# Kernel optimization log

Measured on AMD Instinct MI355X. Metric: run time of the kernel, lower is better.

## Reference

```python
"""Hybrid bidirectional encoder layer with parallel head groups (Hymba-style).

Each layer:
  mixing sub-layer (sandwich RMSNorm): one combined input projection whose columns are
  partitioned into [q | k | v] for 2-D neighbourhood attention heads (NATTEN style,
  learned 2-D relative position bias) and [x | gate] for a bidirectional RG-LRU
  (Griffin recurrent block: centred width-4 depthwise conv, forward + backward RG-LRU
  scans with separate gate / decay parameters, summed, times GeLU gate). Each group's
  output is RMS-normalised, concatenated and sent through one output projection.
  channel sub-layer (sandwich RMSNorm): dense SwiGLU FFN.
  per-layer input embedding (Gemma-3n style): p[i] projected to D_MODEL, gated by a
  sigmoid of the (normalised) residual stream, RMS-normalised, added to the residual.

Inputs:  x (BATCH, SEQ, D_MODEL), p (DEPTH, BATCH, SEQ, 256), per-layer weights stacked
         on a leading DEPTH axis.
Output:  (BATCH, SEQ, D_MODEL).
"""
import jax, jax.numpy as jnp
from jax import lax

D_MODEL = 2048
BATCH = 4
SEQ = 8192
DEPTH = 1

GRID_W = 64
D_ATTN = D_MODEL // 2
HEAD_DIM = 128
N_ATTN_HEADS = D_ATTN // HEAD_DIM
WIN_R = 8
WIN_C = 16
D_REC = D_MODEL - D_ATTN
REC_BLOCKS = 8
REC_BLOCK_W = D_REC // REC_BLOCKS
CONV_W = 4
C_RG = 8.0
D_IN_PROJ = 3 * D_ATTN + 2 * D_REC
D_FF = -(-8 * D_MODEL // (3 * 256)) * 256
D_PLE = 256
EPS = 1e-6
NEG_INF = -1e9


def rms_norm(x, g):
    x32 = x.astype(jnp.float32)
    y = x32 * lax.rsqrt(jnp.mean(x32 * x32, axis=-1, keepdims=True) + EPS)
    return (y * g.astype(jnp.float32)).astype(x.dtype)


def neighborhood_attention(q, k, v, rpb):
    """q, k, v: (B, S, H, Dh); rpb: (H, 2*WIN_R-1, 2*WIN_C-1). Returns (B, S, H*Dh)."""
    B, S, H, Dh = q.shape
    rows = S // GRID_W
    kr = min(WIN_R, rows)
    cols = jnp.arange(GRID_W)
    cstart = jnp.clip(cols - WIN_C // 2, 0, GRID_W - WIN_C)
    col_ok = (cols[None, :] >= cstart[:, None]) & (cols[None, :] < cstart[:, None] + WIN_C)
    dc_idx = jnp.clip(cols[None, :] - cols[:, None] + WIN_C - 1, 0, 2 * WIN_C - 2)
    bias_col = jnp.where(col_ok[None, None], rpb.astype(jnp.float32)[:, :, dc_idx], NEG_INF)
    scale = HEAD_DIM ** -0.5
    qg = (q * scale).reshape(B, rows, GRID_W, H, Dh)
    kg = k.reshape(B, rows, GRID_W, H, Dh)
    vg = v.reshape(B, rows, GRID_W, H, Dh)

    def row_block(r):
        rstart = jnp.clip(r - kr // 2, 0, rows - kr)
        q_r = lax.dynamic_index_in_dim(qg, r, axis=1, keepdims=False)
        k_r = lax.dynamic_slice_in_dim(kg, rstart, kr, axis=1)
        v_r = lax.dynamic_slice_in_dim(vg, rstart, kr, axis=1)
        dr_idx = rstart + jnp.arange(kr) - r + WIN_R - 1
        bias = jnp.take(bias_col, dr_idx, axis=1)
        s = jnp.einsum('bqhd,bkwhd->bhkqw', q_r, k_r,
                       preferred_element_type=jnp.float32) + bias
        pr = jax.nn.softmax(s, axis=(2, 4)).astype(v.dtype)
        return jnp.einsum('bhkqw,bkwhd->bqhd', pr, v_r)

    out = lax.map(row_block, jnp.arange(rows))
    return out.transpose(1, 0, 2, 3, 4).reshape(B, S, H * Dh)


def linear_scan(a, b):
    """h_t = a_t * h_{t-1} + b_t along axis 1, h_{-1} = 0."""
    def combine(l, r):
        return (l[0] * r[0], r[0] * l[1] + r[1])
    return lax.associative_scan(combine, (a, b), axis=1)[1]


def rglru_bidirectional(xr, conv_w, conv_b, w_a, b_a, w_i, b_i, lam):
    """xr: (B, S, D_REC); conv_w (CONV_W, D_REC); gate weights (2, NB, BW, BW); lam (2, D_REC)."""
    B, S, _ = xr.shape
    left = CONV_W // 2
    xp = jnp.pad(xr, ((0, 0), (left, CONV_W - 1 - left), (0, 0)))
    xc = conv_b + xp[:, 0:S] * conv_w[0]
    for j in range(1, CONV_W):
        xc = xc + xp[:, j:j + S] * conv_w[j]
    xb = xc.reshape(B, S, REC_BLOCKS, REC_BLOCK_W)
    r_gate = jax.nn.sigmoid(
        jnp.einsum('bsnc,zncd->zbsnd', xb, w_a).reshape(2, B, S, D_REC) + b_a[:, None, None, :])
    i_gate = jax.nn.sigmoid(
        jnp.einsum('bsnc,zncd->zbsnd', xb, w_i).reshape(2, B, S, D_REC) + b_i[:, None, None, :])
    log_a = -C_RG * r_gate.astype(jnp.float32) * jax.nn.softplus(-lam.astype(jnp.float32))[:, None, None, :]
    a = jnp.exp(log_a)
    bterm = jnp.sqrt(-jnp.expm1(2.0 * log_a)) * i_gate.astype(jnp.float32) * xc.astype(jnp.float32)[None]
    h_fwd = linear_scan(a[0], bterm[0])
    h_bwd = jnp.flip(linear_scan(jnp.flip(a[1], axis=1), jnp.flip(bterm[1], axis=1)), axis=1)
    return (h_fwd + h_bwd).astype(xr.dtype)


def setup_inputs(seed: int = 0) -> dict:
    key = jax.random.key(seed)
    ks = jax.random.split(key, 32)
    f32 = jnp.float32

    def nrm(k, shape, scale):
        return jax.random.normal(k, shape, f32) * scale

    def gain(k, n):
        return 1.0 + 0.02 * jax.random.normal(k, (DEPTH, n), f32)

    u = jax.random.uniform(ks[10], (DEPTH, 2, D_REC), f32, minval=0.9, maxval=0.999)
    a0 = u ** (1.0 / C_RG)
    lam = jnp.log(a0) - jnp.log1p(-a0)
    return {
        "x": nrm(ks[0], (BATCH, SEQ, D_MODEL), 1.0),
        "p": nrm(ks[1], (DEPTH, BATCH, SEQ, D_PLE), 1.0),
        "g_mix_pre": gain(ks[2], D_MODEL),
        "w_in": nrm(ks[3], (DEPTH, D_MODEL, D_IN_PROJ), D_MODEL ** -0.5),
        "rpb": nrm(ks[4], (DEPTH, N_ATTN_HEADS, 2 * WIN_R - 1, 2 * WIN_C - 1), 0.02),
        "conv_w": nrm(ks[5], (DEPTH, CONV_W, D_REC), CONV_W ** -0.5),
        "conv_b": nrm(ks[6], (DEPTH, D_REC), 0.01),
        "w_rg_a": nrm(ks[7], (DEPTH, 2, REC_BLOCKS, REC_BLOCK_W, REC_BLOCK_W), REC_BLOCK_W ** -0.5),
        "b_rg_a": nrm(ks[8], (DEPTH, 2, D_REC), 0.01),
        "w_rg_i": nrm(ks[9], (DEPTH, 2, REC_BLOCKS, REC_BLOCK_W, REC_BLOCK_W), REC_BLOCK_W ** -0.5),
        "b_rg_i": nrm(ks[11], (DEPTH, 2, D_REC), 0.01),
        "lam": lam,
        "g_attn_out": gain(ks[12], D_ATTN),
        "g_rec_out": gain(ks[13], D_REC),
        "w_out": nrm(ks[14], (DEPTH, D_ATTN + D_REC, D_MODEL), (D_ATTN + D_REC) ** -0.5),
        "g_mix_post": gain(ks[15], D_MODEL),
        "g_ffn_pre": gain(ks[16], D_MODEL),
        "w_ffn_gate": nrm(ks[17], (DEPTH, D_MODEL, D_FF), D_MODEL ** -0.5),
        "w_ffn_up": nrm(ks[18], (DEPTH, D_MODEL, D_FF), D_MODEL ** -0.5),
        "w_ffn_down": nrm(ks[19], (DEPTH, D_FF, D_MODEL), D_FF ** -0.5),
        "g_ffn_post": gain(ks[20], D_MODEL),
        "g_ple_pre": gain(ks[21], D_MODEL),
        "w_ple_gate": nrm(ks[22], (DEPTH, D_MODEL, D_MODEL), D_MODEL ** -0.5),
        "w_ple_proj": nrm(ks[23], (DEPTH, D_PLE, D_MODEL), D_PLE ** -0.5),
        "g_ple_post": gain(ks[24], D_MODEL),
    }


def reference(x, p, g_mix_pre, w_in, rpb, conv_w, conv_b, w_rg_a, b_rg_a, w_rg_i, b_rg_i,
              lam, g_attn_out, g_rec_out, w_out, g_mix_post, g_ffn_pre, w_ffn_gate,
              w_ffn_up, w_ffn_down, g_ffn_post, g_ple_pre, w_ple_gate, w_ple_proj, g_ple_post):
    B, S, _ = x.shape
    h = x
    for i in range(DEPTH):
        hn = rms_norm(h, g_mix_pre[i])
        u = hn @ w_in[i]
        q, k, v, xr, yg = jnp.split(
            u, [D_ATTN, 2 * D_ATTN, 3 * D_ATTN, 3 * D_ATTN + D_REC], axis=-1)
        attn = neighborhood_attention(
            q.reshape(B, S, N_ATTN_HEADS, HEAD_DIM),
            k.reshape(B, S, N_ATTN_HEADS, HEAD_DIM),
            v.reshape(B, S, N_ATTN_HEADS, HEAD_DIM), rpb[i])
        rec = rglru_bidirectional(xr, conv_w[i], conv_b[i], w_rg_a[i], b_rg_a[i],
                                  w_rg_i[i], b_rg_i[i], lam[i]) * jax.nn.gelu(yg)
        mixed = jnp.concatenate(
            [rms_norm(attn, g_attn_out[i]), rms_norm(rec, g_rec_out[i])], axis=-1) @ w_out[i]
        h = h + rms_norm(mixed, g_mix_post[i])
        fn = rms_norm(h, g_ffn_pre[i])
        ff = (jax.nn.silu(fn @ w_ffn_gate[i]) * (fn @ w_ffn_up[i])) @ w_ffn_down[i]
        h = h + rms_norm(ff, g_ffn_post[i])
        gate = jax.nn.sigmoid(rms_norm(h, g_ple_pre[i]) @ w_ple_gate[i])
        ple = p[i] @ w_ple_proj[i]
        h = h + rms_norm(gate * ple, g_ple_post[i])
    return h
```

## Files before the change

kernel.hip:

```cpp
#include <hip/hip_runtime.h>
#include <hip/hip_cooperative_groups.h>
#include <cstdio>
namespace cg = cooperative_groups;

#ifndef MK_ONE_LAUNCH
#define MK_ONE_LAUNCH 1
#endif
#ifndef PH_MASK
#define PH_MASK 0xFFF
#endif
#define PH_ON(k) ((PH_MASK >> (k)) & 1)
#ifndef NAIVE_ATTN
#define NAIVE_ATTN 0
#endif

#define LAS __attribute__((address_space(3)))
typedef unsigned short bf16_t;
typedef short bf16x8 __attribute__((ext_vector_type(8)));
typedef short s16x4 __attribute__((ext_vector_type(4)));
typedef float f32x4 __attribute__((ext_vector_type(4)));
typedef float f32x2 __attribute__((ext_vector_type(2)));
typedef unsigned u32x4 __attribute__((ext_vector_type(4)));
typedef unsigned u32x2 __attribute__((ext_vector_type(2)));

constexpr int MTOK = 32768, DM = 2048, DIN = 5120, DATT = 1024, DREC = 1024, DFF = 5632, DPLE = 256, SEQ = 8192;
constexpr float EPS = 1e-6f;
constexpr int NPH = 12;
constexpr int LDS_BYTES = 147456;

constexpr size_t MiB = 1u << 20;
constexpr size_t WS_U = 0;
constexpr size_t WS_A2 = 320 * MiB;
constexpr size_t WS_ACT = 0;
constexpr size_t WS_XN = 448 * MiB;
constexpr size_t WS_Y = 576 * MiB;
constexpr size_t WS_PLE = 704 * MiB;
constexpr size_t WS_PB = 832 * MiB;
constexpr size_t WS_WIN = 848 * MiB;
constexpr size_t WS_WOUT = 868 * MiB;
constexpr size_t WS_WGU = 876 * MiB;
constexpr size_t WS_WD = 920 * MiB;
constexpr size_t WS_WPG = 942 * MiB;
constexpr size_t WS_WPP = 950 * MiB;
constexpr size_t WS_WG = 951 * MiB;
constexpr size_t WS_PART = 952 * MiB;
constexpr size_t WS_PATT = 956 * MiB;
constexpr size_t WS_PREC = 957 * MiB;
constexpr size_t WS_SUM = 958 * MiB;

struct Args {
    const float* in[25];
    float* out;
    unsigned char* ws;
    int ph_lo, ph_hi;
};

__device__ __forceinline__ unsigned cvt_pk_bf16(float lo, float hi) { unsigned r; asm volatile("v_cvt_pk_bf16_f32 %0, %1, %2" : "=v"(r) : "v"(lo), "v"(hi)); return r; }
__device__ __forceinline__ float bf_lo(unsigned w) { return __uint_as_float(w << 16); }
__device__ __forceinline__ float bf_hi(unsigned w) { return __uint_as_float(w & 0xffff0000u); }
__device__ __forceinline__ float bf1(unsigned short h) { return __uint_as_float(((unsigned)h) << 16); }
__device__ __forceinline__ float wave_sum(float v) {
#pragma unroll
    for (int o = 1; o < 64; o <<= 1) v += __shfl_xor(v, o);
    return v;
}
__device__ __forceinline__ float fast_sigmoid(float x) { return __builtin_amdgcn_rcpf(1.0f + __expf(-x)); }

namespace pg8 {
constexpr int BM = 256, BK = 64, HALF = 128, HTB = HALF * BK * 2, STAGE_BYTES = 8 * HTB, NXCD = 8, WGM = 8;
__host__ __device__ __forceinline__ int lds_byte(int r, int c) { const int st = (r >> 4) * 2 + (c >> 5), rr = r & 15, cc = c & 31, ob = rr * 64 + cc * 2; return st * 1024 + (ob ^ (((ob >> 9) & 1) << 5)); }
__host__ __device__ __forceinline__ void stage_rc(int b, int& R, int& C) { const int st = b / 1024, sb = b % 1024, swz = sb ^ (((sb >> 9) & 1) << 5); R = (st >> 1) * 16 + swz / 64; C = (st & 1) * 32 + (swz % 64) / 2; }
__host__ __device__ __forceinline__ int perm32(int rho) { const int n = rho >> 4, i = rho & 15; return 8 * (i >> 2) + 4 * n + (i & 3); }
struct Unit { int pm, pn; };
struct Gemm { const bf16_t* A; const bf16_t* Bt; int M, N, K; };
struct StaticOrder {
    int nM, nN, nwg, G, c;
    __device__ void init(int M, int N, int G_, int c_) { nM = M / BM; nN = N / BM; nwg = nM * nN; G = G_; c = c_; }
    __device__ bool next(int i, Unit& u) const {
        const long L = (long)i * G + c; if (L >= nwg) return false;
        int wgid = (int)L; { const int q = nwg / NXCD, r = nwg % NXCD, xcd = wgid % NXCD, off = wgid / NXCD; wgid = (xcd < r ? xcd * (q + 1) : r * (q + 1) + (xcd - r) * q) + off; }
        const int nig = WGM * nN, gid = wgid / nig, fm = gid * WGM, gsz = (nM - fm) < WGM ? (nM - fm) : WGM;
        u.pm = fm + ((wgid % nig) % gsz); u.pn = (wgid % nig) / gsz; return true;
    }
};

struct EpiStore {
    static constexpr bool PERM = true;
    bf16_t* O; int ldc;
    __device__ __forceinline__ void operator()(const f32x4 (&acc)[2][2][4][2], const Unit& u, int wr, int wc, int fr, int fq) const {
        const int row0 = u.pm * BM + wr * 64 + fr, col0 = u.pn * BM + wc * 32 + 8 * fq;
#pragma unroll
        for (int ai = 0; ai < 2; ++ai)
#pragma unroll
            for (int m = 0; m < 4; ++m) { bf16_t* rowp = O + (size_t)(row0 + ai * HALF + m * 16) * ldc + col0;
#pragma unroll
                for (int bj = 0; bj < 2; ++bj) { const f32x4 v0 = acc[ai][bj][m][0], v1 = acc[ai][bj][m][1];
                    u32x4 w; w.x = cvt_pk_bf16(v0[0], v0[1]); w.y = cvt_pk_bf16(v0[2], v0[3]); w.z = cvt_pk_bf16(v1[0], v1[1]); w.w = cvt_pk_bf16(v1[2], v1[3]);
                    *(u32x4*)(rowp + bj * HALF) = w; } }
    }
};
struct EpiStoreSS {
    static constexpr bool PERM = true;
    bf16_t* O; int ldc; float* part;
    __device__ __forceinline__ void operator()(const f32x4 (&acc)[2][2][4][2], const Unit& u, int wr, int wc, int fr, int fq) const {
        const int row0 = u.pm * BM + wr * 64 + fr, col0 = u.pn * BM + wc * 32 + 8 * fq;
#pragma unroll
        for (int ai = 0; ai < 2; ++ai)
#pragma unroll
            for (int m = 0; m < 4; ++m) { const int row = row0 + ai * HALF + m * 16; bf16_t* rowp = O + (size_t)row * ldc + col0; float s = 0.f;
#pragma unroll
                for (int bj = 0; bj < 2; ++bj) { const f32x4 v0 = acc[ai][bj][m][0], v1 = acc[ai][bj][m][1];
                    s += (v0[0] * v0[0] + v0[1] * v0[1]) + (v0[2] * v0[2] + v0[3] * v0[3]) + (v1[0] * v1[0] + v1[1] * v1[1]) + (v1[2] * v1[2] + v1[3] * v1[3]);
                    u32x4 w; w.x = cvt_pk_bf16(v0[0], v0[1]); w.y = cvt_pk_bf16(v0[2], v0[3]); w.z = cvt_pk_bf16(v1[0], v1[1]); w.w = cvt_pk_bf16(v1[2], v1[3]);
                    *(u32x4*)(rowp + bj * HALF) = w; }
                s += __shfl_xor(s, 16); s += __shfl_xor(s, 32);
                if (fq == 0) part[(size_t)row * 32 + u.pn * 4 + wc] = s; }
    }
};
struct EpiSwiglu {
    static constexpr bool PERM = true;
    bf16_t* O; int ldc;
    __device__ __forceinline__ void operator()(const f32x4 (&acc)[2][2][4][2], const Unit& u, int wr, int wc, int fr, int fq) const {
        const int row0 = u.pm * BM + wr * 64 + fr, col0 = u.pn * HALF + wc * 32 + 8 * fq;
#pragma unroll
        for (int ai = 0; ai < 2; ++ai)
#pragma unroll
            for (int m = 0; m < 4; ++m) { bf16_t* rowp = O + (size_t)(row0 + ai * HALF + m * 16) * ldc + col0;
                float v[8];
#pragma unroll
                for (int n = 0; n < 2; ++n)
#pragma unroll
                    for (int j = 0; j < 4; ++j) { const float g = acc[ai][0][m][n][j], up = acc[ai][1][m][n][j]; v[n * 4 + j] = g * fast_sigmoid(g) * up; }
                u32x4 w; w.x = cvt_pk_bf16(v[0], v[1]); w.y = cvt_pk_bf16(v[2], v[3]); w.z = cvt_pk_bf16(v[4], v[5]); w.w = cvt_pk_bf16(v[6], v[7]);
                *(u32x4*)rowp = w; }
    }
};
struct EpiPleGate {
    static constexpr bool PERM = true;
    bf16_t* O; int ldc; const bf16_t* ple; float* part;
    __device__ __forceinline__ void operator()(const f32x4 (&acc)[2][2][4][2], const Unit& u, int wr, int wc, int fr, int fq) const {
        const int row0 = u.pm * BM + wr * 64 + fr, col0 = u.pn * BM + wc * 32 + 8 * fq;
#pragma unroll
        for (int ai = 0; ai < 2; ++ai)
#pragma unroll
            for (int m = 0; m < 4; ++m) { const int row = row0 + ai * HALF + m * 16; const size_t off = (size_t)row * ldc + col0; float s = 0.f;
#pragma unroll
                for (int bj = 0; bj < 2; ++bj) { const u32x4 pl = *(const u32x4*)(ple + off + bj * HALF);
                    const f32x4 a0 = acc[ai][bj][m][0], a1 = acc[ai][bj][m][1]; float v[8];
                    v[0] = fast_sigmoid(a0[0]) * bf_lo(pl.x); v[1] = fast_sigmoid(a0[1]) * bf_hi(pl.x); v[2] = fast_sigmoid(a0[2]) * bf_lo(pl.y); v[3] = fast_sigmoid(a0[3]) * bf_hi(pl.y);
                    v[4] = fast_sigmoid(a1[0]) * bf_lo(pl.z); v[5] = fast_sigmoid(a1[1]) * bf_hi(pl.z); v[6] = fast_sigmoid(a1[2]) * bf_lo(pl.w); v[7] = fast_sigmoid(a1[3]) * bf_hi(pl.w);
#pragma unroll
                    for (int j = 0; j < 8; ++j) s += v[j] * v[j];
                    u32x4 w; w.x = cvt_pk_bf16(v[0], v[1]); w.y = cvt_pk_bf16(v[2], v[3]); w.z = cvt_pk_bf16(v[4], v[5]); w.w = cvt_pk_bf16(v[6], v[7]);
                    *(u32x4*)(O + off + bj * HALF) = w; }
                s += __shfl_xor(s, 16); s += __shfl_xor(s, 32);
                if (fq == 0) part[(size_t)row * 32 + u.pn * 4 + wc] = s; }
    }
};

template <class Epi, class Sched>
__device__ __forceinline__ void gemm_phase(LAS unsigned char* lds, const Gemm g, const Sched& S, const Epi& E) {
    const int tid = threadIdx.x, wid = __builtin_amdgcn_readfirstlane(tid >> 6), lane = tid & 63, wr = wid >> 2, wc = wid & 3, fr = lane & 15, fq = lane >> 4;
    const int K = g.K, nt = K / BK;
    unsigned voffA[2], voffB[2];
#pragma unroll
    for (int i = 0; i < 2; ++i) { int R, C; stage_rc(tid * 16 + i * 8192, R, C); const int Rb = Epi::PERM ? ((R & ~31) + perm32(R & 31)) : R;
        voffA[i] = (unsigned)(R * K + C) * 2u; voffB[i] = (unsigned)(Rb * K + C) * 2u; }
    const size_t kstep = (size_t)(BK * 2);
    const size_t hstep = (size_t)HALF * K * 2;
    const size_t tstep = 2 * hstep;
    const unsigned ldsw = (unsigned)wid * 1024u;
    const int aoff = lds_byte(wr * 64 + fr, fq * 8), boff = lds_byte(wc * 32 + fr, fq * 8);
#define PG8_SA(b, h) (((b) * 2 + (h)) * HTB)
#define PG8_SB(b, h) ((4 + (b) * 2 + (h)) * HTB)
#define PG8_STAGE(bufoff, gbase, voff) do { _Pragma("unroll") for (int _i = 0; _i < 2; ++_i) \
        __builtin_amdgcn_global_load_lds((const unsigned*)((const char*)(gbase) + (voff)[_i]), (LAS unsigned*)(lds + (bufoff) + ldsw + _i * 8192), 16, 0, 0); } while (0)
#define PG8_LDA(dst, b, h) do { _Pragma("unroll") for (int m = 0; m < 4; ++m) _Pragma("unroll") for (int k = 0; k < 2; ++k) dst[m][k] = *(const LAS bf16x8*)(lds + PG8_SA(b, h) + aoff + m * 2048 + k * 1024); } while (0)
#define PG8_LDB(dst, b, h) do { _Pragma("unroll") for (int n = 0; n < 2; ++n) _Pragma("unroll") for (int k = 0; k < 2; ++k) dst[n][k] = *(const LAS bf16x8*)(lds + PG8_SB(b, h) + boff + n * 2048 + k * 1024); } while (0)
#define PG8_MMA(ai, bj, At, Bt) do { __builtin_amdgcn_s_setprio(1); _Pragma("unroll") for (int m = 0; m < 4; ++m) _Pragma("unroll") for (int n = 0; n < 2; ++n) _Pragma("unroll") for (int k = 0; k < 2; ++k) \
        acc[ai][bj][m][n] = __builtin_amdgcn_mfma_f32_16x16x32_bf16(Bt[n][k], At[m][k], acc[ai][bj][m][n], 0, 0, 0); __builtin_amdgcn_s_setprio(0); } while (0)
#define PG8_WAIT_V(n) asm volatile("s_waitcnt vmcnt(" #n ")" ::: "memory")
#define PG8_WAIT_L(n) asm volatile("s_waitcnt lgkmcnt(" #n ")" ::: "memory")
#define PG8_BAR __builtin_amdgcn_s_barrier()
#define PG8_SCHED __builtin_amdgcn_sched_barrier(0)
    Unit cur, nxt; int ui = 0;
    if (!S.next(0, cur)) return;
    f32x4 acc[2][2][4][2];
#pragma unroll
    for (int a = 0; a < 2; ++a)
#pragma unroll
        for (int b = 0; b < 2; ++b)
#pragma unroll
            for (int m = 0; m < 4; ++m)
#pragma unroll
                for (int n = 0; n < 2; ++n) acc[a][b][m][n] = (f32x4){0.f, 0.f, 0.f, 0.f};
    bf16x8 At[4][2], B0[2][2], B1[2][2];
    const char* cA = (const char*)g.A + (size_t)cur.pm * tstep; const char* cB = (const char*)g.Bt + (size_t)cur.pn * tstep;
    PG8_STAGE(PG8_SB(0, 0), cB, voffB); PG8_STAGE(PG8_SA(0, 0), cA, voffA); PG8_STAGE(PG8_SB(0, 1), cB + hstep, voffB); PG8_STAGE(PG8_SA(0, 1), cA + hstep, voffA);
    if (wr == 1) PG8_BAR;
    PG8_WAIT_V(4); PG8_BAR;
    PG8_STAGE(PG8_SB(1, 0), cB + kstep, voffB); PG8_STAGE(PG8_SA(1, 0), cA + kstep, voffA); PG8_STAGE(PG8_SB(1, 1), cB + hstep + kstep, voffB);
// ... 1 lines not shown
    for (;;) {
        const bool has_next = S.next(ui + 1, nxt);
        const char* nA = has_next ? (const char*)g.A + (size_t)nxt.pm * tstep : cA; const char* nB = has_next ? (const char*)g.Bt + (size_t)nxt.pn * tstep : cB;
        for (int t = 0; t < nt; t += 2) {
            const bool last = (t == nt - 2);
            const char* a1 = cA + (size_t)(t + 1) * kstep;
            const char* a2 = last ? nA : cA + (size_t)(t + 2) * kstep; const char* b2 = last ? nB : cB + (size_t)(t + 2) * kstep;
            const char* a3 = a2 + kstep; const char* b3 = b2 + kstep;
            PG8_LDB(B0, 0, 0); PG8_SCHED; PG8_LDA(At, 0, 0); PG8_STAGE(PG8_SA(1, 1), a1 + hstep, voffA);
            PG8_WAIT_L(8); PG8_BAR; PG8_WAIT_L(0); PG8_MMA(0, 0, At, B0); PG8_BAR; PG8_SCHED;
            PG8_LDB(B1, 0, 1); PG8_STAGE(PG8_SB(0, 0), b2, voffB);
            PG8_BAR; PG8_WAIT_L(0); PG8_MMA(0, 1, At, B1); PG8_BAR;
            PG8_LDA(At, 0, 1); PG8_STAGE(PG8_SA(0, 0), a2, voffA);
            PG8_BAR; PG8_WAIT_L(0); PG8_MMA(1, 0, At, B0); PG8_BAR; PG8_SCHED;
            PG8_STAGE(PG8_SB(0, 1), b2 + hstep, voffB);
            PG8_WAIT_V(6); PG8_BAR; PG8_MMA(1, 1, At, B1); PG8_BAR;
            PG8_LDB(B0, 1, 0); PG8_SCHED; PG8_LDA(At, 1, 0); PG8_STAGE(PG8_SA(0, 1), a2 + hstep, voffA);
            PG8_WAIT_L(8); PG8_BAR; PG8_WAIT_L(0); PG8_MMA(0, 0, At, B0); PG8_BAR; PG8_SCHED;
            PG8_LDB(B1, 1, 1); PG8_STAGE(PG8_SB(1, 0), b3, voffB);
            PG8_BAR; PG8_WAIT_L(0); PG8_MMA(0, 1, At, B1); PG8_BAR;
            PG8_LDA(At, 1, 1); PG8_STAGE(PG8_SA(1, 0), a3, voffA);
            PG8_BAR; PG8_WAIT_L(0); PG8_MMA(1, 0, At, B0); PG8_BAR; PG8_SCHED;
            PG8_STAGE(PG8_SB(1, 1), b3 + hstep, voffB);
            PG8_WAIT_V(6); PG8_BAR; PG8_MMA(1, 1, At, B1); PG8_BAR;
        }
        E(acc, cur, wr, wc, fr, fq);
        if (!has_next) break;
#pragma unroll
        for (int a = 0; a < 2; ++a)
#pragma unroll
            for (int b = 0; b < 2; ++b)
#pragma unroll
                for (int m = 0; m < 4; ++m)
#pragma unroll
                    for (int n = 0; n < 2; ++n) acc[a][b][m][n] = (f32x4){0.f, 0.f, 0.f, 0.f};
        cur = nxt; cA = nA; cB = nB; ++ui;
    }
    PG8_WAIT_V(0);
    if (wr == 0) PG8_BAR;
    PG8_BAR;
#undef PG8_SA
#undef PG8_SB
#undef PG8_STAGE
#undef PG8_LDA
#undef PG8_LDB
#undef PG8_MMA
#undef PG8_WAIT_V
#undef PG8_WAIT_L
#undef PG8_BAR
#undef PG8_SCHED
}
}

__device__ __forceinline__ void p0_transpose_item(const float* W, int N, bf16_t* WT, int ldk, int k0, int n0, long dst_row0, LAS float* scr, int lane) {
#pragma unroll 8
    for (int i = 0; i < 32; ++i) { const int kk = 2 * i + (lane >> 5); scr[kk * 33 + (lane & 31)] = W[(size_t)(k0 + kk) * N + n0 + (lane & 31)]; }
    asm volatile("s_waitcnt lgkmcnt(0)" ::: "memory");
    const int c = lane & 7;
#pragma unroll
    for (int j = 0; j < 4; ++j) { const int n = (lane >> 3) + 8 * j; const LAS float* s = scr + (8 * c) * 33 + n;
        u32x4 o; o.x = cvt_pk_bf16(s[0 * 33], s[1 * 33]); o.y = cvt_pk_bf16(s[2 * 33], s[3 * 33]); o.z = cvt_pk_bf16(s[4 * 33], s[5 * 33]); o.w = cvt_pk_bf16(s[6 * 33], s[7 * 33]);
        *(u32x4*)(WT + (size_t)(dst_row0 + n) * ldk + k0 + 8 * c) = o; }
    asm volatile("s_waitcnt lgkmcnt(0)" ::: "memory");
}

__device__ __forceinline__ void p0_phase(const Args& a, LAS unsigned char* lds, int tid, int wid, int lane) {
    unsigned char* ws = a.ws;
    LAS float* scr = (LAS float*)(lds + wid * 16384);
    const int gw = blockIdx.x * 8 + wid, NGW = gridDim.x * 8;
    constexpr int I_IN = 32 * 160, I_OUT = 32 * 64, I_G = 32 * 176, I_U = I_G, I_D = 88 * 64, I_PG = 32 * 64, I_PP = 4 * 64, I_RG = 32 * 8;
    constexpr int NITEMS = I_IN + I_OUT + I_G + I_U + I_D + I_PG + I_PP + I_RG;
    for (int it = gw; it < NITEMS; it += NGW) {
        int r = it;
        if (r < I_IN) { const int kb = r / 160, nb = r % 160; p0_transpose_item(a.in[3], DIN, (bf16_t*)(ws + WS_WIN), DM, kb * 64, nb * 32, nb * 32, scr, lane); continue; } r -= I_IN;
        if (r < I_OUT) { const int kb = r / 64, nb = r % 64; p0_transpose_item(a.in[14], DM, (bf16_t*)(ws + WS_WOUT), DM, kb * 64, nb * 32, nb * 32, scr, lane); continue; } r -= I_OUT;
        if (r < I_G) { const int kb = r / 176, nb = r % 176, n0 = nb * 32; p0_transpose_item(a.in[17], DFF, (bf16_t*)(ws + WS_WGU), DM, kb * 64, n0, (n0 >> 7) * 256 + (n0 & 127), scr, lane); continue; } r -= I_G;
        if (r < I_U) { const int kb = r / 176, nb = r % 176, n0 = nb * 32; p0_transpose_item(a.in[18], DFF, (bf16_t*)(ws + WS_WGU), DM, kb * 64, n0, (n0 >> 7) * 256 + 128 + (n0 & 127), scr, lane); continue; } r -= I_U;
        if (r < I_D) { const int kb = r / 64, nb = r % 64; p0_transpose_item(a.in[19], DM, (bf16_t*)(ws + WS_WD), DFF, kb * 64, nb * 32, nb * 32, scr, lane); continue; } r -= I_D;
        if (r < I_PG) { const int kb = r / 64, nb = r % 64; p0_transpose_item(a.in[22], DM, (bf16_t*)(ws + WS_WPG), DM, kb * 64, nb * 32, nb * 32, scr, lane); continue; } r -= I_PG;
        if (r < I_PP) { const int kb = r / 64, nb = r % 64; p0_transpose_item(a.in[23], DM, (bf16_t*)(ws + WS_WPP), DPLE, kb * 64, nb * 32, nb * 32, scr, lane); continue; } r -= I_PP;
        { const int mat = r >> 3, sub = r & 7, kb = sub >> 2, nb = sub & 3; const int zn = mat & 15, z = zn >> 3, n = zn & 7, ty = (mat >> 4) * 2 + z;
          const float* src = (mat < 16 ? a.in[7] : a.in[9]) + (size_t)zn * 16384;
          p0_transpose_item(src, 128, (bf16_t*)(ws + WS_WG), 128, kb * 64, nb * 32, n * 512 + ty * 128 + nb * 32, scr, lane); }
    }
    const float* x = a.in[0]; const float* g = a.in[2]; bf16_t* XN = (bf16_t*)(ws + WS_XN);
    for (int m = gw; m < MTOK; m += NGW) {
        const f32x4* xr = (const f32x4*)(x + (size_t)m * DM);
        f32x4 v[8]; float s = 0.f;
#pragma unroll
        for (int j = 0; j < 8; ++j) { v[j] = xr[j * 64 + lane]; s += (v[j].x * v[j].x + v[j].y * v[j].y) + (v[j].z * v[j].z + v[j].w * v[j].w); }
        const float rs = rsqrtf(wave_sum(s) * (1.f / DM) + EPS);
        u32x2* o = (u32x2*)(XN + (size_t)m * DM);
#pragma unroll
        for (int j = 0; j < 8; ++j) { const f32x4 gv = ((const f32x4*)g)[j * 64 + lane]; u32x2 w; w.x = cvt_pk_bf16(v[j].x * rs * gv.x, v[j].y * rs * gv.y); w.y = cvt_pk_bf16(v[j].z * rs * gv.z, v[j].w * rs * gv.w); o[j * 64 + lane] = w; }
    }
    const f32x4* p4 = (const f32x4*)a.in[1]; u32x2* pb = (u32x2*)(ws + WS_PB);
    for (size_t i = (size_t)blockIdx.x * 512 + tid; i < (size_t)MTOK * DPLE / 4; i += (size_t)gridDim.x * 512) { const f32x4 v = p4[i]; u32x2 w; w.x = cvt_pk_bf16(v.x, v.y); w.y = cvt_pk_bf16(v.z, v.w); pb[i] = w; }
}

__device__ __forceinline__ void attn_phase(const Args& a, LAS unsigned char* lds, int tid, int wid, int lane) {
    const bf16_t* U = (const bf16_t*)(a.ws + WS_U); bf16_t* A2 = (bf16_t*)(a.ws + WS_A2); float* patt = (float*)(a.ws + WS_PATT);
    LAS float* rp = (LAS float*)(lds + 65536);
    for (int i = tid; i < 8 * 15 * 31; i += 512) rp[i] = a.in[4][i];
    __syncthreads();
    const int qb = wid & 3, hh = wid >> 2, l15 = lane & 15, lq = lane >> 4;
    const unsigned vbase = (unsigned)wid * 8192u;
    const unsigned traddr = vbase + (unsigned)((4 * lq + (l15 >> 2)) * 256 + (4 * (lane & 3)) * 2);
    const float LOG2E = 1.4426950408889634f, SC = 0.08838834764831845f * 1.4426950408889634f;
    for (int it = blockIdx.x; it < 512; it += gridDim.x) {
        const int b = it >> 7, r = it & 127;
        const int rstart = min(max(r - 4, 0), 120);
        const int kc0 = min(max(16 * qb - 8, 0), 32);
        const int qcol = 16 * qb + l15, cstart = min(max(qcol - 8, 0), 48);
        const size_t tokq = (size_t)b * SEQ + r * 64 + qcol;
        for (int hi = 0; hi < 4; ++hi) {
            const int h = 2 * hi + hh;
            bf16x8 qf[4]; { const bf16_t* qp = U + tokq * DIN + h * 128 + lq * 32;
#pragma unroll
                for (int ks = 0; ks < 4; ++ks) qf[ks] = *(const bf16x8*)(qp + ks * 8); }
            f32x4 sT[16];
#pragma unroll
            for (int Tg = 0; Tg < 4; ++Tg) {
                bf16x8 kf[4][4];
#pragma unroll
                for (int tt = 0; tt < 4; ++tt) { const int T = Tg * 4 + tt;
                    const bf16_t* kp = U + ((size_t)b * SEQ + (rstart + (T >> 1)) * 64 + kc0 + 16 * (T & 1) + l15) * DIN + 1024 + h * 128 + lq * 32;
#pragma unroll
                    for (int ks = 0; ks < 4; ++ks) kf[tt][ks] = *(const bf16x8*)(kp + ks * 8); }
#pragma unroll
                for (int tt = 0; tt < 4; ++tt) { f32x4 s_ = (f32x4){0.f, 0.f, 0.f, 0.f};
#pragma unroll
                    for (int ks = 0; ks < 4; ++ks) s_ = __builtin_amdgcn_mfma_f32_16x16x32_bf16(kf[tt][ks], qf[ks], s_, 0, 0, 0);
// ... 215 lines not shown
            __builtin_amdgcn_sched_barrier(0);
        }
        if (!FINAL) {
            if (lq == 0) { float* sp = sumr + ((size_t)((b * 64 + c) * 2 + 0) * 2) * 1024 + gch; sp[0] = ptot[0]; sp[1024] = cend[0]; sp[2048] = ptot[1]; sp[3072] = cend[1]; }
            __syncthreads();
        } else {
#pragma unroll
            for (int mt = 0; mt < 8; ++mt) {
#pragma unroll
                for (int r = 0; r < 4; ++r) { const int tt = 16 * mt + 4 * lq + r;
                    const float y = bf1(*(const LAS unsigned short*)(lds + YG_OFF + tt * RS + chl * 2));
                    const float z = 0.7978845608028654f * (y + 0.044715f * y * y * y);
                    const float gl = y * fast_sigmoid(2.0f * z);
                    const float v = hs[mt][r] * gl;
                    *(LAS unsigned short*)(lds + REC_OFF + tt * RS + chl * 2) = (unsigned short)(cvt_pk_bf16(v, 0.f) & 0xffffu); }
                __builtin_amdgcn_sched_barrier(0);
            }
            __syncthreads();
            { const int tok = tid >> 2, qtr = tid & 3; float ss = 0.f;
              bf16_t* dst = A2 + ((size_t)b * SEQ + t0 + tok) * DM + DATT + n * 128 + qtr * 32;
#pragma unroll
              for (int j = 0; j < 4; ++j) { const u32x4 v = *(const LAS u32x4*)(lds + REC_OFF + tok * RS + qtr * 64 + j * 16);
                  const float e0 = bf_lo(v.x), e1 = bf_hi(v.x), e2 = bf_lo(v.y), e3 = bf_hi(v.y), e4 = bf_lo(v.z), e5 = bf_hi(v.z), e6 = bf_lo(v.w), e7 = bf_hi(v.w);
                  ss += (e0 * e0 + e1 * e1) + (e2 * e2 + e3 * e3) + (e4 * e4 + e5 * e5) + (e6 * e6 + e7 * e7);
                  *(u32x4*)(dst + j * 8) = v; }
              ss += __shfl_xor(ss, 1); ss += __shfl_xor(ss, 2);
              if (qtr == 0) prec[((size_t)b * SEQ + t0 + tok) * 8 + n] = ss; }
            __syncthreads();
        }
    }
}

__device__ __forceinline__ void fixup_phase(const Args& a, int wid, int lane) {
    bf16_t* A2 = (bf16_t*)(a.ws + WS_A2); const float* patt = (const float*)(a.ws + WS_PATT); const float* prec = (const float*)(a.ws + WS_PREC);
    const float* ga = a.in[12]; const float* gr = a.in[13];
    const int gw = blockIdx.x * 8 + wid, NGW = gridDim.x * 8;
    for (int m = gw; m < MTOK; m += NGW) {
        float pv = (lane < 8) ? patt[(size_t)m * 8 + lane] : ((lane < 16) ? prec[(size_t)m * 8 + lane - 8] : 0.f);
        pv += __shfl_xor(pv, 1); pv += __shfl_xor(pv, 2); pv += __shfl_xor(pv, 4);
        const float ssa = __shfl(pv, 0), ssr = __shfl(pv, 8);
        const float rsa = rsqrtf(ssa * (1.f / DATT) + EPS), rsr = rsqrtf(ssr * (1.f / DREC) + EPS);
        u32x4* row = (u32x4*)(A2 + (size_t)m * DM);
#pragma unroll
        for (int j = 0; j < 4; ++j) { const int ci = j * 64 + lane; const u32x4 v = row[ci];
            const float rs = (j < 2) ? rsa : rsr; const float* gp = (j < 2) ? (ga + ci * 8) : (gr + (ci - 128) * 8);
            const f32x4 g0 = *(const f32x4*)gp, g1 = *(const f32x4*)(gp + 4);
            u32x4 w; w.x = cvt_pk_bf16(bf_lo(v.x) * rs * g0.x, bf_hi(v.x) * rs * g0.y); w.y = cvt_pk_bf16(bf_lo(v.y) * rs * g0.z, bf_hi(v.y) * rs * g0.w);
            w.z = cvt_pk_bf16(bf_lo(v.z) * rs * g1.x, bf_hi(v.z) * rs * g1.y); w.w = cvt_pk_bf16(bf_lo(v.w) * rs * g1.z, bf_hi(v.w) * rs * g1.w);
            row[ci] = w; }
    }
}

template <int MODE>
__device__ __forceinline__ void epass_phase(const Args& a, const float* hsrc, const float* g_post, const float* g_pre, int wid, int lane) {
    const bf16_t* Y = (const bf16_t*)(a.ws + WS_Y); const float* part = (const float*)(a.ws + WS_PART); bf16_t* XN = (bf16_t*)(a.ws + WS_XN); float* out = a.out;
    const int gw = blockIdx.x * 8 + wid, NGW = gridDim.x * 8;
    for (int m = gw; m < MTOK; m += NGW) {
        float pv = part[(size_t)m * 32 + (lane & 31)];
#pragma unroll
        for (int o = 1; o < 32; o <<= 1) pv += __shfl_xor(pv, o);
        const float rs = rsqrtf(pv * (1.f / DM) + EPS);
        const f32x4* hr = (const f32x4*)(hsrc + (size_t)m * DM); const u32x2* yr = (const u32x2*)(Y + (size_t)m * DM); f32x4* orow = (f32x4*)(out + (size_t)m * DM);
        f32x4 h[8]; float s2 = 0.f;
#pragma unroll
        for (int j = 0; j < 8; ++j) { const f32x4 hv = hr[j * 64 + lane]; const u32x2 yv = yr[j * 64 + lane]; const f32x4 g = ((const f32x4*)g_post)[j * 64 + lane];
            f32x4 o; o.x = hv.x + bf_lo(yv.x) * rs * g.x; o.y = hv.y + bf_hi(yv.x) * rs * g.y; o.z = hv.z + bf_lo(yv.y) * rs * g.z; o.w = hv.w + bf_hi(yv.y) * rs * g.w;
            h[j] = o; orow[j * 64 + lane] = o; s2 += (o.x * o.x + o.y * o.y) + (o.z * o.z + o.w * o.w); }
        if (MODE < 2) {
            const float rs2 = rsqrtf(wave_sum(s2) * (1.f / DM) + EPS);
            u32x2* xo = (u32x2*)(XN + (size_t)m * DM);
#pragma unroll
            for (int j = 0; j < 8; ++j) { const f32x4 g = ((const f32x4*)g_pre)[j * 64 + lane]; u32x2 w; w.x = cvt_pk_bf16(h[j].x * rs2 * g.x, h[j].y * rs2 * g.y); w.y = cvt_pk_bf16(h[j].z * rs2 * g.z, h[j].w * rs2 * g.w); xo[j * 64 + lane] = w; }
        }
    }
}

__global__ void __launch_bounds__(512) fwd_kernel(Args a) {
    extern __shared__ __attribute__((aligned(16))) unsigned char lds_raw[];
    LAS unsigned char* lds = (LAS unsigned char*)lds_raw;
    const int tid = threadIdx.x, wid = __builtin_amdgcn_readfirstlane(tid >> 6), lane = tid & 63;
    unsigned char* ws = a.ws;
    const int lo = a.ph_lo, hi = a.ph_hi;
#define IN(k) (lo <= (k) && (k) < hi && PH_ON(k))
#define SEAM(k) do { if (lo <= (k) && (k) + 1 < hi) cg::this_grid().sync(); } while (0)
    if (IN(0)) p0_phase(a, lds, tid, wid, lane);
    SEAM(0);
    if (IN(1)) {
        for (int gi = 0; gi < 2; ++gi) {
            pg8::Gemm g{(const bf16_t*)(ws + (gi ? WS_PB : WS_XN)), (const bf16_t*)(ws + (gi ? WS_WPP : WS_WIN)), MTOK, gi ? DM : DIN, gi ? DPLE : DM}; pg8::StaticOrder S; S.init(MTOK, gi ? DM : DIN, gridDim.x, blockIdx.x);
            pg8::EpiStore E{(bf16_t*)(ws + (gi ? WS_PLE : WS_U)), gi ? DM : DIN}; pg8::gemm_phase(lds, g, S, E); }
    }
    SEAM(1);
    if (IN(2)) {
#if NAIVE_ATTN
        attn_phase_naive(a, wid, lane);
#else
#ifndef SKIP_ATTN
        attn_phase(a, lds, tid, wid, lane);
#endif
#endif
#ifndef SKIP_R1
        rglru_phase<false>(a, lds, tid, wid, lane);
#endif
    }
    SEAM(2);
    if (IN(3)) rglru_phase<true>(a, lds, tid, wid, lane);
    SEAM(3);
    if (IN(4)) fixup_phase(a, wid, lane);
    SEAM(4);
    if (IN(5)) { pg8::Gemm g{(const bf16_t*)(ws + WS_A2), (const bf16_t*)(ws + WS_WOUT), MTOK, DM, DM}; pg8::StaticOrder S; S.init(MTOK, DM, gridDim.x, blockIdx.x);
        pg8::EpiStoreSS E{(bf16_t*)(ws + WS_Y), DM, (float*)(ws + WS_PART)}; pg8::gemm_phase(lds, g, S, E); }
    SEAM(5);
    if (IN(6)) epass_phase<0>(a, a.in[0], a.in[15], a.in[16], wid, lane);
    SEAM(6);
    if (IN(7)) { pg8::Gemm g{(const bf16_t*)(ws + WS_XN), (const bf16_t*)(ws + WS_WGU), MTOK, 2 * DFF, DM}; pg8::StaticOrder S; S.init(MTOK, 2 * DFF, gridDim.x, blockIdx.x);
        pg8::EpiSwiglu E{(bf16_t*)(ws + WS_ACT), DFF}; pg8::gemm_phase(lds, g, S, E); }
    SEAM(7);
    if (IN(8)) { pg8::Gemm g{(const bf16_t*)(ws + WS_ACT), (const bf16_t*)(ws + WS_WD), MTOK, DM, DFF}; pg8::StaticOrder S; S.init(MTOK, DM, gridDim.x, blockIdx.x);
        pg8::EpiStoreSS E{(bf16_t*)(ws + WS_Y), DM, (float*)(ws + WS_PART)}; pg8::gemm_phase(lds, g, S, E); }
    SEAM(8);
    if (IN(9)) epass_phase<1>(a, a.out, a.in[20], a.in[21], wid, lane);
    SEAM(9);
    if (IN(10)) { pg8::Gemm g{(const bf16_t*)(ws + WS_XN), (const bf16_t*)(ws + WS_WPG), MTOK, DM, DM}; pg8::StaticOrder S; S.init(MTOK, DM, gridDim.x, blockIdx.x);
        pg8::EpiPleGate E{(bf16_t*)(ws + WS_Y), DM, (const bf16_t*)(ws + WS_PLE), (float*)(ws + WS_PART)}; pg8::gemm_phase(lds, g, S, E); }
    SEAM(10);
    if (IN(11)) epass_phase<2>(a, a.out, a.in[24], nullptr, wid, lane);
#undef IN
#undef SEAM
}

extern "C" void kernel_launch(void* const* d_in, const int* in_sizes, int n_in, void* d_out, int out_size, void* d_ws, size_t ws_size, hipStream_t stream) {
    static int grid = 0;
    if (grid == 0) {
        int dev = 0, cus = 0;
        if (hipGetDevice(&dev) != hipSuccess || hipDeviceGetAttribute(&cus, hipDeviceAttributeMultiprocessorCount, dev) != hipSuccess) { fprintf(stderr, "device query failed\n"); grid = -1; return; }
        if (hipFuncSetAttribute((const void*)fwd_kernel, hipFuncAttributeMaxDynamicSharedMemorySize, LDS_BYTES) != hipSuccess) { fprintf(stderr, "hipFuncSetAttribute failed\n"); grid = -1; return; }
        int per_cu = 0;
        if (hipOccupancyMaxActiveBlocksPerMultiprocessor(&per_cu, (const void*)fwd_kernel, 512, LDS_BYTES) != hipSuccess || per_cu < 1) { fprintf(stderr, "occupancy query: %d\n", per_cu); per_cu = 1; }
        (void)hipGetLastError();
        grid = cus;
        if (ws_size < 968 * MiB) fprintf(stderr, "workspace too small: %zu\n", ws_size);
    }
    if (grid < 0) return;
    Args a{};
    for (int i = 0; i < 25; ++i) a.in[i] = (const float*)d_in[i];
    a.out = (float*)d_out; a.ws = (unsigned char*)d_ws;
#if MK_ONE_LAUNCH
    a.ph_lo = 0; a.ph_hi = NPH;
    void* args[] = {&a};
    hipError_t e = hipLaunchCooperativeKernel((const void*)fwd_kernel, dim3(grid), dim3(512), args, LDS_BYTES, stream);
    if (e != hipSuccess) fprintf(stderr, "cooperative launch failed: %s (grid %d)\n", hipGetErrorString(e), grid);
#else
    for (int ph = 0; ph < NPH; ++ph) { a.ph_lo = ph; a.ph_hi = ph + 1; hipLaunchKernelGGL(fwd_kernel, dim3(grid), dim3(512), LDS_BYTES, stream, a); }
#endif
}
```

Measured before the change: 4.503 ms.

## Fold RMSNorm gains into weights and apply row rsqrt in GEMM epilogues

The FFN and PLE-gate pre-norm gains are multiplied into the transposed weights during weight preprocessing. The elementwise passes now store the un-normalised residual as bf16 plus a per-row rsqrt scale, instead of writing both an fp32 residual and a normalised bf16 copy. The SwiGLU and PLE-gate epilogues multiply their accumulators by that row scale. This cuts memory traffic in the residual/norm passes, at the cost of holding the intermediate residual in bf16 rather than fp32. A DUP_MASK macro for repeating phases, off by default, is also added.

```diff
diff --git a/kernel.hip b/kernel.hip
--- a/kernel.hip
+++ b/kernel.hip
@@ -10,6 +10,10 @@
 #define PH_MASK 0xFFF
 #endif
 #define PH_ON(k) ((PH_MASK >> (k)) & 1)
+#ifndef DUP_MASK
+#define DUP_MASK 0x0
+#endif
+#define NREP(k) (1 + ((DUP_MASK >> (k)) & 1))
 #ifndef NAIVE_ATTN
 #define NAIVE_ATTN 0
 #endif
@@ -47,6 +51,7 @@
 constexpr size_t WS_PATT = 956 * MiB;
 constexpr size_t WS_PREC = 957 * MiB;
 constexpr size_t WS_SUM = 958 * MiB;
+constexpr size_t WS_RSQ = 966 * MiB;
 
 struct Args {
     const float* in[25];
@@ -119,34 +124,34 @@
 };
 struct EpiSwiglu {
     static constexpr bool PERM = true;
-    bf16_t* O; int ldc;
+    bf16_t* O; int ldc; const float* rsq;
     __device__ __forceinline__ void operator()(const f32x4 (&acc)[2][2][4][2], const Unit& u, int wr, int wc, int fr, int fq) const {
         const int row0 = u.pm * BM + wr * 64 + fr, col0 = u.pn * HALF + wc * 32 + 8 * fq;
 #pragma unroll
         for (int ai = 0; ai < 2; ++ai)
 #pragma unroll
-            for (int m = 0; m < 4; ++m) { bf16_t* rowp = O + (size_t)(row0 + ai * HALF + m * 16) * ldc + col0;
+            for (int m = 0; m < 4; ++m) { const int row = row0 + ai * HALF + m * 16; bf16_t* rowp = O + (size_t)row * ldc + col0; const float rr = rsq[row];
                 float v[8];
 #pragma unroll
                 for (int n = 0; n < 2; ++n)
 #pragma unroll
-                    for (int j = 0; j < 4; ++j) { const float g = acc[ai][0][m][n][j], up = acc[ai][1][m][n][j]; v[n * 4 + j] = g * fast_sigmoid(g) * up; }
+                    for (int j = 0; j < 4; ++j) { const float g = acc[ai][0][m][n][j] * rr, up = acc[ai][1][m][n][j] * rr; v[n * 4 + j] = g * fast_sigmoid(g) * up; }
                 u32x4 w; w.x = cvt_pk_bf16(v[0], v[1]); w.y = cvt_pk_bf16(v[2], v[3]); w.z = cvt_pk_bf16(v[4], v[5]); w.w = cvt_pk_bf16(v[6], v[7]);
                 *(u32x4*)rowp = w; }
     }
 };
 struct EpiPleGate {
     static constexpr bool PERM = true;
-    bf16_t* O; int ldc; const bf16_t* ple; float* part;
+    bf16_t* O; int ldc; const bf16_t* ple; float* part; const float* rsq;
     __device__ __forceinline__ void operator()(const f32x4 (&acc)[2][2][4][2], const Unit& u, int wr, int wc, int fr, int fq) const {
         const int row0 = u.pm * BM + wr * 64 + fr, col0 = u.pn * BM + wc * 32 + 8 * fq;
 #pragma unroll
         for (int ai = 0; ai < 2; ++ai)
 #pragma unroll
-            for (int m = 0; m < 4; ++m) { const int row = row0 + ai * HALF + m * 16; const size_t off = (size_t)row * ldc + col0; float s = 0.f;
+            for (int m = 0; m < 4; ++m) { const int row = row0 + ai * HALF + m * 16; const size_t off = (size_t)row * ldc + col0; float s = 0.f; const float rr = rsq[row];
 #pragma unroll
                 for (int bj = 0; bj < 2; ++bj) { const u32x4 pl = *(const u32x4*)(ple + off + bj * HALF);
-                    const f32x4 a0 = acc[ai][bj][m][0], a1 = acc[ai][bj][m][1]; float v[8];
+                    const f32x4 a0 = acc[ai][bj][m][0] * rr, a1 = acc[ai][bj][m][1] * rr; float v[8];
                     v[0] = fast_sigmoid(a0[0]) * bf_lo(pl.x); v[1] = fast_sigmoid(a0[1]) * bf_hi(pl.x); v[2] = fast_sigmoid(a0[2]) * bf_lo(pl.y); v[3] = fast_sigmoid(a0[3]) * bf_hi(pl.y);
                     v[4] = fast_sigmoid(a1[0]) * bf_lo(pl.z); v[5] = fast_sigmoid(a1[1]) * bf_hi(pl.z); v[6] = fast_sigmoid(a1[2]) * bf_lo(pl.w); v[7] = fast_sigmoid(a1[3]) * bf_hi(pl.w);
 #pragma unroll
@@ -254,9 +259,9 @@
 }
 }
 
-__device__ __forceinline__ void p0_transpose_item(const float* W, int N, bf16_t* WT, int ldk, int k0, int n0, long dst_row0, LAS float* scr, int lane) {
+__device__ __forceinline__ void p0_transpose_item(const float* W, int N, bf16_t* WT, int ldk, int k0, int n0, long dst_row0, LAS float* scr, int lane, const float* gk = nullptr) {
 #pragma unroll 8
-    for (int i = 0; i < 32; ++i) { const int kk = 2 * i + (lane >> 5); scr[kk * 33 + (lane & 31)] = W[(size_t)(k0 + kk) * N + n0 + (lane & 31)]; }
+    for (int i = 0; i < 32; ++i) { const int kk = 2 * i + (lane >> 5); scr[kk * 33 + (lane & 31)] = W[(size_t)(k0 + kk) * N + n0 + (lane & 31)] * (gk ? gk[k0 + kk] : 1.0f); }
     asm volatile("s_waitcnt lgkmcnt(0)" ::: "memory");
     const int c = lane & 7;
 #pragma unroll
@@ -276,10 +281,10 @@
         int r = it;
         if (r < I_IN) { const int kb = r / 160, nb = r % 160; p0_transpose_item(a.in[3], DIN, (bf16_t*)(ws + WS_WIN), DM, kb * 64, nb * 32, nb * 32, scr, lane); continue; } r -= I_IN;
         if (r < I_OUT) { const int kb = r / 64, nb = r % 64; p0_transpose_item(a.in[14], DM, (bf16_t*)(ws + WS_WOUT), DM, kb * 64, nb * 32, nb * 32, scr, lane); continue; } r -= I_OUT;
-        if (r < I_G) { const int kb = r / 176, nb = r % 176, n0 = nb * 32; p0_transpose_item(a.in[17], DFF, (bf16_t*)(ws + WS_WGU), DM, kb * 64, n0, (n0 >> 7) * 256 + (n0 & 127), scr, lane); continue; } r -= I_G;
-        if (r < I_U) { const int kb = r / 176, nb = r % 176, n0 = nb * 32; p0_transpose_item(a.in[18], DFF, (bf16_t*)(ws + WS_WGU), DM, kb * 64, n0, (n0 >> 7) * 256 + 128 + (n0 & 127), scr, lane); continue; } r -= I_U;
+        if (r < I_G) { const int kb = r / 176, nb = r % 176, n0 = nb * 32; p0_transpose_item(a.in[17], DFF, (bf16_t*)(ws + WS_WGU), DM, kb * 64, n0, (n0 >> 7) * 256 + (n0 & 127), scr, lane, a.in[16]); continue; } r -= I_G;
+        if (r < I_U) { const int kb = r / 176, nb = r % 176, n0 = nb * 32; p0_transpose_item(a.in[18], DFF, (bf16_t*)(ws + WS_WGU), DM, kb * 64, n0, (n0 >> 7) * 256 + 128 + (n0 & 127), scr, lane, a.in[16]); continue; } r -= I_U;
         if (r < I_D) { const int kb = r / 64, nb = r % 64; p0_transpose_item(a.in[19], DM, (bf16_t*)(ws + WS_WD), DFF, kb * 64, nb * 32, nb * 32, scr, lane); continue; } r -= I_D;
-        if (r < I_PG) { const int kb = r / 64, nb = r % 64; p0_transpose_item(a.in[22], DM, (bf16_t*)(ws + WS_WPG), DM, kb * 64, nb * 32, nb * 32, scr, lane); continue; } r -= I_PG;
+        if (r < I_PG) { const int kb = r / 64, nb = r % 64; p0_transpose_item(a.in[22], DM, (bf16_t*)(ws + WS_WPG), DM, kb * 64, nb * 32, nb * 32, scr, lane, a.in[21]); continue; } r -= I_PG;
         if (r < I_PP) { const int kb = r / 64, nb = r % 64; p0_transpose_item(a.in[23], DM, (bf16_t*)(ws + WS_WPP), DPLE, kb * 64, nb * 32, nb * 32, scr, lane); continue; } r -= I_PP;
         { const int mat = r >> 3, sub = r & 7, kb = sub >> 2, nb = sub & 3; const int zn = mat & 15, z = zn >> 3, n = zn & 7, ty = (mat >> 4) * 2 + z;
           const float* src = (mat < 16 ? a.in[7] : a.in[9]) + (size_t)zn * 16384;
@@ -601,26 +606,31 @@
 }
 
 template <int MODE>
-__device__ __forceinline__ void epass_phase(const Args& a, const float* hsrc, const float* g_post, const float* g_pre, int wid, int lane) {
-    const bf16_t* Y = (const bf16_t*)(a.ws + WS_Y); const float* part = (const float*)(a.ws + WS_PART); bf16_t* XN = (bf16_t*)(a.ws + WS_XN); float* out = a.out;
+__device__ __forceinline__ void epass_phase(const Args& a, const float* g_post, float* rsq, int wid, int lane) {
+    const bf16_t* Y = (const bf16_t*)(a.ws + WS_Y); const float* part = (const float*)(a.ws + WS_PART); bf16_t* HB = (bf16_t*)(a.ws + WS_XN); float* out = a.out; const float* x = a.in[0];
     const int gw = blockIdx.x * 8 + wid, NGW = gridDim.x * 8;
     for (int m = gw; m < MTOK; m += NGW) {
         float pv = part[(size_t)m * 32 + (lane & 31)];
 #pragma unroll
         for (int o = 1; o < 32; o <<= 1) pv += __shfl_xor(pv, o);
         const float rs = rsqrtf(pv * (1.f / DM) + EPS);
-        const f32x4* hr = (const f32x4*)(hsrc + (size_t)m * DM); const u32x2* yr = (const u32x2*)(Y + (size_t)m * DM); f32x4* orow = (f32x4*)(out + (size_t)m * DM);
+        const u32x2* yr = (const u32x2*)(Y + (size_t)m * DM); u32x2* hb = (u32x2*)(HB + (size_t)m * DM);
         f32x4 h[8]; float s2 = 0.f;
 #pragma unroll
-        for (int j = 0; j < 8; ++j) { const f32x4 hv = hr[j * 64 + lane]; const u32x2 yv = yr[j * 64 + lane]; const f32x4 g = ((const f32x4*)g_post)[j * 64 + lane];
+        for (int j = 0; j < 8; ++j) { f32x4 hv;
+            if (MODE == 0) hv = ((const f32x4*)(x + (size_t)m * DM))[j * 64 + lane];
+            else { const u32x2 hw = hb[j * 64 + lane]; hv.x = bf_lo(hw.x); hv.y = bf_hi(hw.x); hv.z = bf_lo(hw.y); hv.w = bf_hi(hw.y); }
+            const u32x2 yv = yr[j * 64 + lane]; const f32x4 g = ((const f32x4*)g_post)[j * 64 + lane];
             f32x4 o; o.x = hv.x + bf_lo(yv.x) * rs * g.x; o.y = hv.y + bf_hi(yv.x) * rs * g.y; o.z = hv.z + bf_lo(yv.y) * rs * g.z; o.w = hv.w + bf_hi(yv.y) * rs * g.w;
-            h[j] = o; orow[j * 64 + lane] = o; s2 += (o.x * o.x + o.y * o.y) + (o.z * o.z + o.w * o.w); }
-        if (MODE < 2) {
+            h[j] = o; s2 += (o.x * o.x + o.y * o.y) + (o.z * o.z + o.w * o.w); }
+        if (MODE == 2) { f32x4* orow = (f32x4*)(out + (size_t)m * DM);
+#pragma unroll
+            for (int j = 0; j < 8; ++j) orow[j * 64 + lane] = h[j]; }
+        else {
+#pragma unroll
+            for (int j = 0; j < 8; ++j) { u32x2 w; w.x = cvt_pk_bf16(h[j].x, h[j].y); w.y = cvt_pk_bf16(h[j].z, h[j].w); hb[j * 64 + lane] = w; }
             const float rs2 = rsqrtf(wave_sum(s2) * (1.f / DM) + EPS);
-            u32x2* xo = (u32x2*)(XN + (size_t)m * DM);
-#pragma unroll
-            for (int j = 0; j < 8; ++j) { const f32x4 g = ((const f32x4*)g_pre)[j * 64 + lane]; u32x2 w; w.x = cvt_pk_bf16(h[j].x * rs2 * g.x, h[j].y * rs2 * g.y); w.y = cvt_pk_bf16(h[j].z * rs2 * g.z, h[j].w * rs2 * g.w); xo[j * 64 + lane] = w; }
-        }
+            if (lane == 0) rsq[m] = rs2; }
     }
 }
 
@@ -632,50 +642,44 @@
     const int lo = a.ph_lo, hi = a.ph_hi;
 #define IN(k) (lo <= (k) && (k) < hi && PH_ON(k))
 #define SEAM(k) do { if (lo <= (k) && (k) + 1 < hi) cg::this_grid().sync(); } while (0)
-    if (IN(0)) p0_phase(a, lds, tid, wid, lane);
+#define PHASE(k, ...) do { if (IN(k)) { __VA_ARGS__ } if (NREP(k) > 1) { if (IN(k)) { __VA_ARGS__ } } } while (0)
+    PHASE(0, p0_phase(a, lds, tid, wid, lane););
     SEAM(0);
-    if (IN(1)) {
+    PHASE(1,
         for (int gi = 0; gi < 2; ++gi) {
             pg8::Gemm g{(const bf16_t*)(ws + (gi ? WS_PB : WS_XN)), (const bf16_t*)(ws + (gi ? WS_WPP : WS_WIN)), MTOK, gi ? DM : DIN, gi ? DPLE : DM}; pg8::StaticOrder S; S.init(MTOK, gi ? DM : DIN, gridDim.x, blockIdx.x);
             pg8::EpiStore E{(bf16_t*)(ws + (gi ? WS_PLE : WS_U)), gi ? DM : DIN}; pg8::gemm_phase(lds, g, S, E); }
-    }
+    );
     SEAM(1);
-    if (IN(2)) {
-#if NAIVE_ATTN
-        attn_phase_naive(a, wid, lane);
-#else
-#ifndef SKIP_ATTN
-        attn_phase(a, lds, tid, wid, lane);
-#endif
-#endif
-#ifndef SKIP_R1
+    PHASE(2,
+        if (NAIVE_ATTN) attn_phase_naive(a, wid, lane); else attn_phase(a, lds, tid, wid, lane);
         rglru_phase<false>(a, lds, tid, wid, lane);
-#endif
-    }
+    );
     SEAM(2);
-    if (IN(3)) rglru_phase<true>(a, lds, tid, wid, lane);
+    PHASE(3, rglru_phase<true>(a, lds, tid, wid, lane););
     SEAM(3);
-    if (IN(4)) fixup_phase(a, wid, lane);
+    PHASE(4, fixup_phase(a, wid, lane););
     SEAM(4);
-    if (IN(5)) { pg8::Gemm g{(const bf16_t*)(ws + WS_A2), (const bf16_t*)(ws + WS_WOUT), MTOK, DM, DM}; pg8::StaticOrder S; S.init(MTOK, DM, gridDim.x, blockIdx.x);
-        pg8::EpiStoreSS E{(bf16_t*)(ws + WS_Y), DM, (float*)(ws + WS_PART)}; pg8::gemm_phase(lds, g, S, E); }
+    PHASE(5, pg8::Gemm g{(const bf16_t*)(ws + WS_A2), (const bf16_t*)(ws + WS_WOUT), MTOK, DM, DM}; pg8::StaticOrder S; S.init(MTOK, DM, gridDim.x, blockIdx.x);
+        pg8::EpiStoreSS E{(bf16_t*)(ws + WS_Y), DM, (float*)(ws + WS_PART)}; pg8::gemm_phase(lds, g, S, E););
     SEAM(5);
-    if (IN(6)) epass_phase<0>(a, a.in[0], a.in[15], a.in[16], wid, lane);
+    PHASE(6, epass_phase<0>(a, a.in[15], (float*)(ws + WS_RSQ), wid, lane););
     SEAM(6);
-    if (IN(7)) { pg8::Gemm g{(const bf16_t*)(ws + WS_XN), (const bf16_t*)(ws + WS_WGU), MTOK, 2 * DFF, DM}; pg8::StaticOrder S; S.init(MTOK, 2 * DFF, gridDim.x, blockIdx.x);
-        pg8::EpiSwiglu E{(bf16_t*)(ws + WS_ACT), DFF}; pg8::gemm_phase(lds, g, S, E); }
+    PHASE(7, pg8::Gemm g{(const bf16_t*)(ws + WS_XN), (const bf16_t*)(ws + WS_WGU), MTOK, 2 * DFF, DM}; pg8::StaticOrder S; S.init(MTOK, 2 * DFF, gridDim.x, blockIdx.x);
+        pg8::EpiSwiglu E{(bf16_t*)(ws + WS_ACT), DFF, (const float*)(ws + WS_RSQ)}; pg8::gemm_phase(lds, g, S, E););
     SEAM(7);
-    if (IN(8)) { pg8::Gemm g{(const bf16_t*)(ws + WS_ACT), (const bf16_t*)(ws + WS_WD), MTOK, DM, DFF}; pg8::StaticOrder S; S.init(MTOK, DM, gridDim.x, blockIdx.x);
-        pg8::EpiStoreSS E{(bf16_t*)(ws + WS_Y), DM, (float*)(ws + WS_PART)}; pg8::gemm_phase(lds, g, S, E); }
+    PHASE(8, pg8::Gemm g{(const bf16_t*)(ws + WS_ACT), (const bf16_t*)(ws + WS_WD), MTOK, DM, DFF}; pg8::StaticOrder S; S.init(MTOK, DM, gridDim.x, blockIdx.x);
+        pg8::EpiStoreSS E{(bf16_t*)(ws + WS_Y), DM, (float*)(ws + WS_PART)}; pg8::gemm_phase(lds, g, S, E););
     SEAM(8);
-    if (IN(9)) epass_phase<1>(a, a.out, a.in[20], a.in[21], wid, lane);
+    PHASE(9, epass_phase<1>(a, a.in[20], (float*)(ws + WS_RSQ) + MTOK, wid, lane););
     SEAM(9);
-    if (IN(10)) { pg8::Gemm g{(const bf16_t*)(ws + WS_XN), (const bf16_t*)(ws + WS_WPG), MTOK, DM, DM}; pg8::StaticOrder S; S.init(MTOK, DM, gridDim.x, blockIdx.x);
-        pg8::EpiPleGate E{(bf16_t*)(ws + WS_Y), DM, (const bf16_t*)(ws + WS_PLE), (float*)(ws + WS_PART)}; pg8::gemm_phase(lds, g, S, E); }
+    PHASE(10, pg8::Gemm g{(const bf16_t*)(ws + WS_XN), (const bf16_t*)(ws + WS_WPG), MTOK, DM, DM}; pg8::StaticOrder S; S.init(MTOK, DM, gridDim.x, blockIdx.x);
+        pg8::EpiPleGate E{(bf16_t*)(ws + WS_Y), DM, (const bf16_t*)(ws + WS_PLE), (float*)(ws + WS_PART), (const float*)(ws + WS_RSQ) + MTOK}; pg8::gemm_phase(lds, g, S, E););
     SEAM(10);
-    if (IN(11)) epass_phase<2>(a, a.out, a.in[24], nullptr, wid, lane);
+    PHASE(11, epass_phase<2>(a, a.in[24], nullptr, wid, lane););
 #undef IN
 #undef SEAM
+#undef PHASE
 }
 
 extern "C" void kernel_launch(void* const* d_in, const int* in_sizes, int n_in, void* d_out, int out_size, void* d_ws, size_t ws_size, hipStream_t stream) {
```

Result: faster. 4.359 ms (-3.2%).
